# Kernel tuning notes

Measured on AMD Instinct MI355X. Metric: run time of the kernel, lower is better.

Reference implementation:

```python
"""One inference step of a hybrid diffusion / flow-matching backbone (DEPTH layers).

Each layer runs two parallel token mixers on one adaLN-modulated RMS-normalised input:
  A) FNet Fourier mixing over 4 channel groups (real part of the orthonormal DFT over positions x group
     channels; latent positions are the 2-D grid rows x GRID_W columns), then a linear map;
  B) bidirectional Mamba-2 SSD with grouped B/C heads, centred depthwise conv on x/B/C, chunked scans
     (one per direction, separate dt / A parameters, summed), SiLU(z) gate and gated RMSNorm,
     then a branch projection.
The branches are merged with per-channel sigmoid gates and one output projection, followed by an
adaLN-modulated squared-ReLU MLP. Residuals are gated by the adaLN gates. One final RMSNorm.

Context tokens are an un-noised prefix: same weights, modulated by c_ctx, reading only context.
Latent SSD scans start from the cached final context scan state of the same direction.

Inputs:
  x_prompt        (BATCH, SEQ, D_MODEL)            context tokens of new requests
  x_sample        (DEC_BATCH, DEC_SEQ, D_MODEL)    noisy latent tokens (grid DEC_SEQ//GRID_W x GRID_W)
  state_ssm_fwd   (DEC_BATCH, DEPTH, N_HEADS, HEAD_DIM, D_STATE)  cached final forward context scan state
  state_ssm_bwd   (DEC_BATCH, DEPTH, N_HEADS, HEAD_DIM, D_STATE)  cached final backward context scan state
  c               (DEC_BATCH, D_MODEL)             conditioning vector of the latent requests
  c_ctx           (D_MODEL,)                       learned context modulation vector
  weights (stacked with leading DEPTH axis)
Output tuple:
  (y_prompt      (BATCH, SEQ, D_MODEL),
   y_sample      (DEC_BATCH, DEC_SEQ, D_MODEL),
   new_state_fwd (BATCH, DEPTH, N_HEADS, HEAD_DIM, D_STATE),
   new_state_bwd (BATCH, DEPTH, N_HEADS, HEAD_DIM, D_STATE))
"""
import jax, jax.numpy as jnp
from jax import lax
import numpy as np

D_MODEL = 1024
BATCH = 32
SEQ = 256
DEPTH = 1
DEC_BATCH = 2
DEC_SEQ = 2048

GRID_W = 64
F_GROUPS = 4
F_GROUP_W = D_MODEL // 4
F_WIDTH = F_GROUPS * F_GROUP_W
D_INNER = 2 * D_MODEL
HEAD_DIM = 64
N_HEADS = D_INNER // HEAD_DIM
N_BC_GROUPS = 4
HEADS_PER_GROUP = N_HEADS // N_BC_GROUPS
D_STATE = 128
CONV_W = 5
CHUNK = 128
D_FF = 4 * D_MODEL
N_BRANCH = 2
N_MOD = 6
D_XBC = D_INNER + 2 * N_BC_GROUPS * D_STATE
D_IN_PROJ = F_WIDTH + D_INNER + D_XBC + 2 * N_HEADS + N_BRANCH * D_MODEL
SPLITS = (F_WIDTH, F_WIDTH + D_INNER, F_WIDTH + D_INNER + D_XBC,
          F_WIDTH + D_INNER + D_XBC + 2 * N_HEADS)
EPS = 1e-6


def rmsnorm(x, g):
    xf = x.astype(jnp.float32)
    y = xf * lax.rsqrt(jnp.mean(xf * xf, axis=-1, keepdims=True) + EPS)
    return (y * g.astype(jnp.float32)).astype(x.dtype)


def dwconv_centred(u, w, b):
    y = lax.conv_general_dilated(
        u, w[:, None, :].astype(u.dtype), window_strides=(1,),
        padding=[(CONV_W // 2, CONV_W // 2)],
        dimension_numbers=('NWC', 'WIO', 'NWC'), feature_group_count=u.shape[-1])
    return y + b.astype(u.dtype)


def fourier_mix(u, grid):
    b, l, _ = u.shape
    uf = u.astype(jnp.float32).reshape(b, l, F_GROUPS, F_GROUP_W)
    if grid:
        rows = l // GRID_W
        uf = uf.reshape(b, rows, GRID_W, F_GROUPS, F_GROUP_W)
        y = jnp.fft.fftn(uf, axes=(1, 2, 4), norm="ortho").real
    else:
        y = jnp.fft.fftn(uf, axes=(1, 3), norm="ortho").real
    return y.reshape(b, l, F_WIDTH).astype(u.dtype)


def ssd_scan(xh, dt, A, Bm, Cm, h0):
    """Chunked Mamba-2 SSD. xh (b,l,H,P), dt (b,l,H), A (H,), Bm/Cm (b,l,G,N), h0 (b,H,P,N); float32."""
    b, l = xh.shape[:2]
    nc = l // CHUNK
    G, R = N_BC_GROUPS, HEADS_PER_GROUP
    x = xh.reshape(b, nc, CHUNK, G, R, HEAD_DIM)
    dtc = dt.reshape(b, nc, CHUNK, G, R)
    acum = jnp.cumsum(dtc * A.reshape(G, R), axis=2)
    xdt = x * dtc[..., None]
    Bc = Bm.reshape(b, nc, CHUNK, G, D_STATE)
    Cc = Cm.reshape(b, nc, CHUNK, G, D_STATE)
    seg = acum[:, :, :, None] - acum[:, :, None, :]
    lower = jnp.tril(jnp.ones((CHUNK, CHUNK), dtype=bool))[:, :, None, None]
    Lmat = jnp.exp(jnp.where(lower, seg, -jnp.inf))
    cb = jnp.einsum('bcign,bcjgn->bcijg', Cc, Bc)
    y_diag = jnp.einsum('bcijg,bcijgr,bcjgrp->bcigrp', cb, Lmat, xdt)
    decay = jnp.exp(acum[:, :, -1:] - acum)
    states = jnp.einsum('bcjgn,bcjgr,bcjgrp->bcgrpn', Bc, decay, xdt)
    chunk_decay = jnp.exp(acum[:, :, -1])

    def step(h, inp):
        s, dcy = inp
        return h * dcy[..., None, None] + s, h

    h0g = h0.reshape(b, G, R, HEAD_DIM, D_STATE)
    h_fin, h_enter = lax.scan(step, h0g, (jnp.moveaxis(states, 1, 0), jnp.moveaxis(chunk_decay, 1, 0)))
    h_enter = jnp.moveaxis(h_enter, 0, 1)
    y_off = jnp.einsum('bcign,bcgrpn,bcigr->bcigrp', Cc, h_enter, jnp.exp(acum))
    y = (y_diag + y_off).reshape(b, l, N_HEADS, HEAD_DIM)
    return y, h_fin.reshape(b, N_HEADS, HEAD_DIM, D_STATE)


def ssd_mixer(z, xbc, dt_raw, h_f0, h_b0, conv_w, conv_b, dt_bias, A_log, D_skip, norm_g):
    f32 = jnp.float32
    b, l, _ = xbc.shape
    xbc = jax.nn.silu(dwconv_centred(xbc, conv_w, conv_b))
    xs, Bm, Cm = jnp.split(xbc, [D_INNER, D_INNER + N_BC_GROUPS * D_STATE], axis=-1)
    xh = xs.astype(f32).reshape(b, l, N_HEADS, HEAD_DIM)
    Bm = Bm.astype(f32).reshape(b, l, N_BC_GROUPS, D_STATE)
    Cm = Cm.astype(f32).reshape(b, l, N_BC_GROUPS, D_STATE)
    dt = jax.nn.softplus(dt_raw.astype(f32).reshape(b, l, 2, N_HEADS) + dt_bias.astype(f32))
    A = -jnp.exp(A_log.astype(f32))
    y_f, h_f = ssd_scan(xh, dt[:, :, 0], A[0], Bm, Cm, h_f0.astype(f32))
    flip = lambda t: jnp.flip(t, axis=1)
    y_b, h_b = ssd_scan(flip(xh), flip(dt[:, :, 1]), A[1], flip(Bm), flip(Cm), h_b0.astype(f32))
    y = y_f + flip(y_b) + xh * D_skip.astype(f32)[:, None]
    y = y.reshape(b, l, D_INNER) * jax.nn.silu(z.astype(f32))
    return rmsnorm(y, norm_g).astype(z.dtype), h_f, h_b


def layer(x, mod, h_f0, h_b0, grid, norm1_g, w_in, w_fourier, conv_w, conv_b, dt_bias, A_log,
          D_skip, ssd_norm_g, w_ssd_out, w_out, norm2_g, w_ff1, w_ff2):
    shift1, scale1, gate1, shift2, scale2, gate2 = [mod[:, k][:, None] for k in range(N_MOD)]
    h = rmsnorm(x, norm1_g) * (1 + scale1) + shift1
    proj = h @ w_in
    u_f, z, xbc, dt_raw, gates = jnp.split(proj, list(SPLITS), axis=-1)
    y_f = fourier_mix(u_f, grid) @ w_fourier
    y_s, h_f, h_b = ssd_mixer(z, xbc, dt_raw, h_f0, h_b0, conv_w, conv_b, dt_bias, A_log,
                              D_skip, ssd_norm_g)
    y_s = y_s @ w_ssd_out
    g_f, g_s = jnp.split(jax.nn.sigmoid(gates), N_BRANCH, axis=-1)
    x = x + gate1 * ((g_f * y_f + g_s * y_s) @ w_out)
    h2 = rmsnorm(x, norm2_g) * (1 + scale2) + shift2
    x = x + gate2 * (jnp.square(jax.nn.relu(h2 @ w_ff1)) @ w_ff2)
    return x, h_f, h_b


def setup_inputs(seed: int = 0) -> dict:
    key = jax.random.key(seed)
    ks = jax.random.split(key, 32)
    f32 = jnp.float32
    nrm = lambda k, shape, s: jax.random.normal(k, shape, f32) * s
    dt0 = jnp.exp(jax.random.uniform(ks[10], (DEPTH, 2, N_HEADS), f32, np.log(1e-3), np.log(1e-1)))
    return {
        "x_prompt": nrm(ks[0], (BATCH, SEQ, D_MODEL), 1.0),
        "x_sample": nrm(ks[1], (DEC_BATCH, DEC_SEQ, D_MODEL), 1.0),
        "state_ssm_fwd": nrm(ks[2], (DEC_BATCH, DEPTH, N_HEADS, HEAD_DIM, D_STATE), 0.1),
        "state_ssm_bwd": nrm(ks[3], (DEC_BATCH, DEPTH, N_HEADS, HEAD_DIM, D_STATE), 0.1),
        "c": nrm(ks[4], (DEC_BATCH, D_MODEL), 1.0),
        "c_ctx": nrm(ks[5], (D_MODEL,), 1.0),
        "w_mod": nrm(ks[6], (DEPTH, D_MODEL, N_MOD * D_MODEL), D_MODEL ** -0.5),
        "b_mod": nrm(ks[7], (DEPTH, N_MOD * D_MODEL), 0.02),
        "norm1_g": 1.0 + nrm(ks[8], (DEPTH, D_MODEL), 0.02),
        "w_in": nrm(ks[9], (DEPTH, D_MODEL, D_IN_PROJ), D_MODEL ** -0.5),
        "w_fourier": nrm(ks[11], (DEPTH, F_WIDTH, D_MODEL), F_WIDTH ** -0.5),
        "conv_w": nrm(ks[12], (DEPTH, CONV_W, D_XBC), CONV_W ** -0.5),
        "conv_b": nrm(ks[13], (DEPTH, D_XBC), 0.02),
        "dt_bias": dt0 + jnp.log(-jnp.expm1(-dt0)),
        "A_log": jnp.log(jax.random.uniform(ks[14], (DEPTH, 2, N_HEADS), f32, 1.0, 16.0)),
        "D_skip": 1.0 + nrm(ks[15], (DEPTH, N_HEADS), 0.1),
        "ssd_norm_g": 1.0 + nrm(ks[16], (DEPTH, D_INNER), 0.02),
        "w_ssd_out": nrm(ks[17], (DEPTH, D_INNER, D_MODEL), D_INNER ** -0.5),
        "w_out": nrm(ks[18], (DEPTH, D_MODEL, D_MODEL), D_MODEL ** -0.5),
        "norm2_g": 1.0 + nrm(ks[19], (DEPTH, D_MODEL), 0.02),
        "w_ff1": nrm(ks[20], (DEPTH, D_MODEL, D_FF), D_MODEL ** -0.5),
        "w_ff2": nrm(ks[21], (DEPTH, D_FF, D_MODEL), D_FF ** -0.5),
        "final_norm_g": 1.0 + nrm(ks[22], (D_MODEL,), 0.02),
    }


def reference(x_prompt, x_sample, state_ssm_fwd, state_ssm_bwd, c, c_ctx, w_mod, b_mod, norm1_g,
              w_in, w_fourier, conv_w, conv_b, dt_bias, A_log, D_skip, ssd_norm_g, w_ssd_out,
              w_out, norm2_g, w_ff1, w_ff2, final_norm_g):
    bp = x_prompt.shape[0]
    xp, xs = x_prompt, x_sample
    zeros = jnp.zeros((bp, N_HEADS, HEAD_DIM, D_STATE), jnp.float32)
    new_f, new_b = [], []
    for i in range(DEPTH):
        mod_ctx = (jax.nn.silu(c_ctx)[None] @ w_mod[i] + b_mod[i]).reshape(1, N_MOD, D_MODEL)
        mod_lat = (jax.nn.silu(c) @ w_mod[i] + b_mod[i]).reshape(c.shape[0], N_MOD, D_MODEL)
        lw = (norm1_g[i], w_in[i], w_fourier[i], conv_w[i], conv_b[i], dt_bias[i], A_log[i],
              D_skip[i], ssd_norm_g[i], w_ssd_out[i], w_out[i], norm2_g[i], w_ff1[i], w_ff2[i])
        xp, hf, hb = layer(xp, mod_ctx, zeros, zeros, False, *lw)
        new_f.append(hf.astype(x_prompt.dtype))
        new_b.append(hb.astype(x_prompt.dtype))
        xs, _, _ = layer(xs, mod_lat, state_ssm_fwd[:, i], state_ssm_bwd[:, i], True, *lw)
    y_prompt = rmsnorm(xp, final_norm_g)
    y_sample = rmsnorm(xs, final_norm_g)
    new_state_fwd = jnp.stack(new_f, axis=1)
    new_state_bwd = jnp.stack(new_b, axis=1)
    return (y_prompt, y_sample, new_state_fwd, new_state_bwd)
```

## Files before the change

kernel.hip:

```cpp
#include <hip/hip_runtime.h>
#include <hip/hip_cooperative_groups.h>
#include <cstdio>
#include <cstdint>
namespace cg = cooperative_groups;

#ifndef PHMASK
#define PHMASK 0xFFFF
#endif
#define PH_ON(n) ((PHMASK >> (n)) & 1)
#ifndef REPEAT_PH
#define REPEAT_PH -1
#endif
#ifndef ONE_LAUNCH
#define ONE_LAUNCH 1
#endif

typedef unsigned short bf16_t;
typedef short bf16x8 __attribute__((ext_vector_type(8)));
typedef float f32x16 __attribute__((ext_vector_type(16)));

#define NT 512
constexpr int T = 12288, TP = 8192;
constexpr int NPH = 13;
constexpr size_t MiB = 1048576;
// ... 276 lines not shown
__device__ __forceinline__ void phase_norm(const Params& p, int which) {
    const int lane = tid_opaque() & 63, wid = tid_opaque() >> 6;
    const float* mod = (const float*)(p.ws + WS_MOD);
    const float* g = which == 0 ? p.in[8] : (which == 1 ? p.in[19] : p.in[22]);
    bf16_t* dst = which == 0 ? (bf16_t*)((unsigned char*)p.out + DO_H1) : (bf16_t*)(p.ws + WS_H2);
    for (int t = blockIdx.x * 8 + wid; t < T; t += gridDim.x * 8) {
        const float* src = which == 0 ? xrow(p, t) : p.out + (size_t)t * 1024;
        float4 v[4]; float ss = 0.f;
#pragma unroll
        for (int i = 0; i < 4; ++i) { v[i] = *(const float4*)(src + i * 256 + lane * 4); ss += v[i].x * v[i].x + v[i].y * v[i].y + v[i].z * v[i].z + v[i].w * v[i].w; }
#pragma unroll
        for (int o = 32; o > 0; o >>= 1) ss += __shfl_xor(ss, o);
        const float rstd = rsqrtf(ss * (1.f / 1024.f) + 1e-6f);
        if (which == 2) {
#pragma unroll
            for (int i = 0; i < 4; ++i) { const int c = i * 256 + lane * 4; const float4 gg = *(const float4*)(g + c);
                float4 o; o.x = v[i].x * rstd * gg.x; o.y = v[i].y * rstd * gg.y; o.z = v[i].z * rstd * gg.z; o.w = v[i].w * rstd * gg.w;
                *(float4*)(p.out + (size_t)t * 1024 + c) = o; }
        } else {
            const float* mrow = mod + modidx(t) * 6144 + (which == 0 ? 0 : 3072);
#pragma unroll
            for (int i = 0; i < 4; ++i) { const int c = i * 256 + lane * 4; const float4 gg = *(const float4*)(g + c);
                const float4 sh = *(const float4*)(mrow + c), sc = *(const float4*)(mrow + 1024 + c);
                const float o0 = v[i].x * rstd * gg.x * (1.f + sc.x) + sh.x, o1 = v[i].y * rstd * gg.y * (1.f + sc.y) + sh.y;
                const float o2 = v[i].z * rstd * gg.z * (1.f + sc.z) + sh.z, o3 = v[i].w * rstd * gg.w * (1.f + sc.w) + sh.w;
                *(uint2*)(dst + (size_t)t * 1024 + c) = make_uint2(pk2(o0, o1), pk2(o2, o3)); }
        }
    }
}

__device__ __forceinline__ void phase_inproj(const Params& p, unsigned char* lds) {
    const bf16_t* h1 = (const bf16_t*)((unsigned char*)p.out + DO_H1);
    const bf16_t* W = (const bf16_t*)(p.ws + WS_WIN);
    bf16_t* uf = (bf16_t*)((unsigned char*)p.out + DO_UF);
    bf16_t* zs = (bf16_t*)(p.ws + WS_ZS);
    bf16_t* xbc = (bf16_t*)(p.ws + WS_XBC);
    float* dtb = (float*)(p.ws + WS_DTB);
    bf16_t* gates = (bf16_t*)((unsigned char*)p.out + DO_GATES);
    const float* dt_bias = p.in[13];
    auto epi = [&](const f32x16& a, int rb, int cb, int lane) {
        if (cb >= 8256) return;
        if (cb >= 6144 && cb < 6208) {
            const int j = cb - 6144 + (lane & 31); const float bias = dt_bias[j];
#pragma unroll
            for (int r = 0; r < 16; ++r) { const float x = a[r] + bias; dtb[(size_t)(rb + (r & 3) + 8 * (r >> 2)) * 64 + j] = x > 20.f ? x : log1pf(__expf(x)); }
        } else {
            bf16_t* dst; int ld, c0; bool sg = false;
            if (cb < 1024) { dst = uf; ld = 1024; c0 = cb; }
            else if (cb < 3072) { dst = zs; ld = 2048; c0 = cb - 1024; }
            else if (cb < 6144) { dst = xbc; ld = 3072; c0 = cb - 3072; }
            else { dst = gates; ld = 2048; c0 = cb - 6208; sg = true; }
            bf16_t* dp = dst + (size_t)rb * ld + c0 + (lane & 31);
            if (sg) {
#pragma unroll
                for (int r = 0; r < 16; ++r) dp[(size_t)((r & 3) + 8 * (r >> 2)) * ld] = f2bf(sigmf(a[r]));
            } else {
#pragma unroll
                for (int r = 0; r < 16; ++r) dp[(size_t)((r & 3) + 8 * (r >> 2)) * ld] = f2bf(a[r]);
            }
        }
    };
    for_tiles(48, 32, [&](int mt, int nt) {
        f32x16 acc[2][4]; zero_acc<2, 4>(acc);
        gemm_mainloop<2, 64, 4>(acc, h1 + (size_t)mt * 256 * 1024, 1024, W + (size_t)nt * 256 * 1024, 1024, 1024, lds);
        const int lane = tid_opaque() & 63, wid = tid_opaque() >> 6, wr = wid >> 1, wc = wid & 1;
#pragma unroll
        for (int mi = 0; mi < 2; ++mi)
#pragma unroll
            for (int ni = 0; ni < 4; ++ni)
                epi(acc[mi][ni], mt * 256 + wr * 64 + mi * 32 + 4 * (lane >> 5), __builtin_amdgcn_readfirstlane(nt * 256 + wc * 128 + ni * 32), lane);
    });
    for (int mt = (int)gridDim.x - 1 - (int)blockIdx.x; mt < 48; mt += gridDim.x) {
        f32x16 acc[2][2]; zero_acc<2>(acc);
        gemm_mainloop<2>(acc, h1 + (size_t)mt * 256 * 1024, 1024, W + (size_t)8192 * 1024, 1024, 1024, lds);
        const int lane = tid_opaque() & 63, wid = tid_opaque() >> 6, wr = wid >> 1, wc = wid & 1;
#pragma unroll
        for (int mi = 0; mi < 2; ++mi)
#pragma unroll
            for (int ni = 0; ni < 2; ++ni)
                epi(acc[mi][ni], mt * 256 + wr * 64 + mi * 32 + 4 * (lane >> 5), __builtin_amdgcn_readfirstlane(8192 + wc * 64 + ni * 32), lane);
    }
}

__device__ __forceinline__ void conv_item(const Params& p, int item, unsigned char* lds) {
    const int tid = tid_opaque();
    const int q = item / 48, sl = item % 48;
    const int sstart = q < 64 ? (q >> 1) * 256 : TP + ((q - 64) >> 4) * 2048;
    const int send = sstart + (q < 64 ? 256 : 2048);
    const int t0 = q * 128;
    const bf16_t* xbc = (const bf16_t*)(p.ws + WS_XBC);
    bf16_t* sIn = (bf16_t*)lds;
    bf16_t* sOut = (bf16_t*)(lds + 132 * 144);
    float* sW = (float*)(lds + 132 * 144 + 128 * 144);
    __syncthreads();
    for (int idx = tid; idx < 132 * 8; idx += NT) { const int row = idx >> 3, v = idx & 7; const int t = t0 - 2 + row;
        uint4 val = make_uint4(0, 0, 0, 0);
        if (t >= sstart && t < send) val = *(const uint4*)(xbc + (size_t)t * 3072 + sl * 64 + v * 8);
        *(uint4*)(sIn + row * 72 + v * 8) = val; }
    if (tid < 320) sW[tid] = p.in[11][(tid >> 6) * 3072 + sl * 64 + (tid & 63)];
    else if (tid < 384) sW[tid] = p.in[12][sl * 64 + (tid - 320)];
    __syncthreads();
    {
        const int j = tid >> 2, c0 = (tid & 3) * 16;
        float o[16];
#pragma unroll
        for (int c = 0; c < 16; ++c) o[c] = sW[320 + c0 + c];
#pragma unroll
        for (int k = 0; k < 5; ++k) {
            const uint4 a = *(const uint4*)(sIn + (j + k) * 72 + c0), b = *(const uint4*)(sIn + (j + k) * 72 + c0 + 8);
            const unsigned w[8] = {a.x, a.y, a.z, a.w, b.x, b.y, b.z, b.w};
#pragma unroll
            for (int u = 0; u < 8; ++u) { o[2 * u] += sW[k * 64 + c0 + 2 * u] * __uint_as_float(w[u] << 16); o[2 * u + 1] += sW[k * 64 + c0 + 2 * u + 1] * __uint_as_float(w[u] & 0xffff0000u); }
        }
        unsigned pk[8];
#pragma unroll
        for (int u = 0; u < 8; ++u) pk[u] = pk2(siluf(o[2 * u]), siluf(o[2 * u + 1]));
        *(uint4*)(sOut + j * 72 + c0) = make_uint4(pk[0], pk[1], pk[2], pk[3]);
        *(uint4*)(sOut + j * 72 + c0 + 8) = make_uint4(pk[4], pk[5], pk[6], pk[7]);
    }
    __syncthreads();
    if (sl >= 32) {
        const int s2 = sl - 32, isC = s2 >= 8, g = (s2 & 7) >> 1, nh = s2 & 1;
        bf16_t* dst = (bf16_t*)(p.ws + (isC ? WS_CM : WS_BM)) + (size_t)(q * 4 + g) * 128 * 128 + nh * 64;
#pragma unroll
        for (int i = 0; i < 2; ++i) { const int idx = tid + i * NT, j = idx >> 3, v = idx & 7; *(uint4*)(dst + (size_t)j * 128 + v * 8) = *(const uint4*)(sOut + j * 72 + v * 8); }
    }
    if (sl < 40) {
        bf16_t* dst;
        if (sl < 32) dst = (bf16_t*)(p.ws + WS_XT) + (size_t)(q * 32 + sl) * 64 * 128;
        else { const int s2 = sl - 32; dst = (bf16_t*)(p.ws + WS_BT) + (size_t)(q * 4 + (s2 >> 1)) * 128 * 128 + (size_t)(s2 & 1) * 64 * 128; }
        const int ch = tid >> 3, jv = tid & 7;
#pragma unroll
        for (int i = 0; i < 2; ++i) { const int j0 = jv * 8 + i * 64; unsigned pk[4];
#pragma unroll
            for (int u = 0; u < 4; ++u) pk[u] = (unsigned)sOut[(j0 + 2 * u) * 72 + ch] | ((unsigned)sOut[(j0 + 2 * u + 1) * 72 + ch] << 16);
            *(uint4*)(dst + (size_t)ch * 128 + j0) = make_uint4(pk[0], pk[1], pk[2], pk[3]); }
    }
}

__device__ __forceinline__ void phase_conv_f1(const Params& p, unsigned char* lds) {
    const bf16_t* csc = (const bf16_t*)(p.ws + WS_CSC);
    const bf16_t* uf = (const bf16_t*)((unsigned char*)p.out + DO_UF);
    (void)csc; (void)uf;
    for (int item = blockIdx.x; item < 96 * 48; item += gridDim.x) conv_item(p, item, lds);
}

__device__ __forceinline__ void phase_f1(const Params& p, unsigned char* lds) {
    const bf16_t* csc = (const bf16_t*)(p.ws + WS_CSC);
    const bf16_t* uf = (const bf16_t*)((unsigned char*)p.out + DO_UF);
    bf16_t* z1p = (bf16_t*)(p.ws + WS_Z1P);
    bf16_t* z1s = (bf16_t*)(p.ws + WS_Z1S);
    for (int id = blockIdx.x; id < 768; id += gridDim.x) {
        const int g = id / 192, rem = id % 192, mt = rem / 96, nt = rem % 96;
        f32x16 acc[2][2]; zero_acc<2>(acc);
        gemm_mainloop<2>(acc, csc + (size_t)mt * 256 * 256, 256, uf + (size_t)nt * 128 * 1024 + g * 256, 1024, 256, lds);
        for_each_acc<2>(acc, 0, nt * 128, [&](int chp, int t, float& v) {
            if (t < TP) { const int b = t >> 8, l = t & 255; z1p[((size_t)(b * 4 + g) * 256 + chp) * 512 + mt * 256 + l] = f2bf(v); }
            else { const int ts = t - TP, b = ts >> 11, l = ts & 2047; z1s[((size_t)(b * 4 + g) * 256 + chp) * 4096 + mt * 2048 + l] = f2bf(v); }
        });
    }
}

__device__ __forceinline__ void phase_f2(const Params& p, unsigned char* lds) {
    const bf16_t* a256 = (const bf16_t*)(p.ws + WS_A256);
    const bf16_t* apos = (const bf16_t*)((unsigned char*)p.out + DO_APOS);
    const bf16_t* z1p = (const bf16_t*)(p.ws + WS_Z1P);
    const bf16_t* z1s = (const bf16_t*)(p.ws + WS_Z1S);
    bf16_t* yfm = (bf16_t*)(p.ws + WS_YFM);
    for (int id = blockIdx.x; id < 512; id += gridDim.x) {
        if (id < 256) {
            const int bg = id >> 5, rem = id & 31, mt = rem >> 1, nt = rem & 1;
            f32x16 acc[1][2]; zero_acc<1>(acc);
            gemm_mainloop<1, 128>(acc, apos + (size_t)mt * 128 * 4096, 4096, z1s + (size_t)(bg * 256 + nt * 128) * 4096, 4096, 4096, lds);
            const int b = bg >> 2, g = bg & 3;
            for_each_acc<1>(acc, mt * 128, nt * 128, [&](int lp, int chp, float& v) { yfm[(size_t)(TP + b * 2048 + lp) * 1024 + g * 256 + chp] = f2bf(v); });
        } else {
            const int i2 = id - 256, bg = i2 >> 1, nt = i2 & 1;
            f32x16 acc[2][2]; zero_acc<2>(acc);
            gemm_mainloop<2>(acc, a256, 512, z1p + (size_t)(bg * 256 + nt * 128) * 512, 512, 512, lds);
            const int b = bg >> 2, g = bg & 3;
            for_each_acc<2>(acc, 0, nt * 128, [&](int lp, int chp, float& v) { yfm[(size_t)(b * 256 + lp) * 1024 + g * 256 + chp] = f2bf(v); });
        }
    }
}

__device__ __forceinline__ void ssd_item(const Params& p, int seq, int h, int mode, unsigned char* lds) {
    const int tid = tid_opaque(), lane = tid & 63, wid = tid >> 6;
    const bool samp = seq >= 32;
    const int nc = samp ? 16 : 2;
    const int q0 = samp ? 64 + (seq - 32) * 16 : seq * 2;
    const int g = h >> 3;
    unsigned char* sC = lds;
    unsigned char* sB = lds + 34816;
    unsigned char* sX = lds + 69632;
    unsigned char* sH = lds + 87040;
    unsigned char* sXw = lds + 104448;
    float* sCum = (float*)(lds + 121856);
    float* sDt = sCum + 128;
    const bf16_t* gXT = (const bf16_t*)(p.ws + WS_XT);
    const bf16_t* gCM = (const bf16_t*)(p.ws + WS_CM);
    const bf16_t* gBM = (const bf16_t*)(p.ws + WS_BM);
    const bf16_t* gBT = (const bf16_t*)(p.ws + WS_BT);
    const float* dtb = (const float*)(p.ws + WS_DTB);
    bf16_t* yssd = (mode == 1) ? (bf16_t*)(p.ws + WS_YSB2) - (size_t)TP * 2048 : (bf16_t*)(p.ws + WS_YSSD);
    const float Dh = p.in[15][h];
    const int npass = mode == 2 ? 2 : 1;
    const int wr = wid >> 1, wc = wid & 1;
    const int wp = wid >> 2, wn = wid & 3;
    const int l31o = lane & 31;

#pragma unroll 1
    for (int pass = 0; pass < npass; ++pass) {
        const int dir = mode == 2 ? 1 - pass : mode;
        const bool rmw = (mode == 2 && pass == 1);
        const float Aneg = -__expf(p.in[14][dir * 32 + h]);
        f32x16 hacc;
        if (samp) {
            const float* st = p.in[2 + dir] + (size_t)((seq - 32) * 32 + h) * 8192;
#pragma unroll
            for (int r = 0; r < 16; ++r) hacc[r] = st[(wp * 32 + rowmap(r, lane)) * 128 + wn * 32 + l31o];
        } else {
#pragma unroll
            for (int r = 0; r < 16; ++r) hacc[r] = 0.f;
        }
#pragma unroll 1
        for (int step = 0; step < nc; ++step) {
            int ln = lane; asm volatile("" : "+v"(ln));
// ... 31 lines not shown
            if (rmw) {
#pragma unroll
                for (int r = 0; r < 16; ++r) yprev[r] = bf2f(yp[(size_t)(wr * 32 + rowmap(r, ln)) * 2048]);
            }
            const uint4 rx0 = *(const uint4*)(srcX + goff), rx1 = *(const uint4*)(srcX + goff + 32 * 128);
            *(uint4*)(sX + soff) = rx0; *(uint4*)(sX + soff + 32 * 272) = rx1;
#pragma unroll
            for (int r = 0; r < 16; ++r) *(bf16_t*)(sH + (wp * 32 + rowmap(r, ln)) * 272 + (wn * 32 + l31) * 2) = f2bf(hacc[r]);
            __syncthreads();
            const float cend = dir == 0 ? sCum[127] : sCum[0];
            {
                float wj[8];
#pragma unroll
                for (int u = 0; u < 8; ++u) wj[u] = __expf(cend - sCum[lv * 8 + u]) * sDt[lv * 8 + u];
#define XW(w, a, b) pk2(__uint_as_float((w) << 16) * wj[a], __uint_as_float((w) & 0xffff0000u) * wj[b])
                *(uint4*)(sXw + soff) = make_uint4(XW(rx0.x, 0, 1), XW(rx0.y, 2, 3), XW(rx0.z, 4, 5), XW(rx0.w, 6, 7));
                *(uint4*)(sXw + soff + 32 * 272) = make_uint4(XW(rx1.x, 0, 1), XW(rx1.y, 2, 3), XW(rx1.z, 4, 5), XW(rx1.w, 6, 7));
#undef XW
            }
            f32x16 cb0, cb1, yo;
#pragma unroll
            for (int r = 0; r < 16; ++r) { cb0[r] = 0.f; cb1[r] = 0.f; yo[r] = 0.f; }
#pragma unroll 2
            for (int ks = 0; ks < 8; ++ks) {
                const int ko = ks * 32 + lh * 16;
                const bf16x8 a = *(const bf16x8*)(sC + (wr * 32 + l31) * 272 + ko);
                const bf16x8 b0 = *(const bf16x8*)(sB + (wc * 64 + l31) * 272 + ko);
                const bf16x8 b1 = *(const bf16x8*)(sB + (wc * 64 + 32 + l31) * 272 + ko);
                const bf16x8 bh = *(const bf16x8*)(sH + (wc * 32 + l31) * 272 + ko);
                cb0 = __builtin_amdgcn_mfma_f32_32x32x16_bf16(a, b0, cb0, 0, 0, 0);
                cb1 = __builtin_amdgcn_mfma_f32_32x32x16_bf16(a, b1, cb1, 0, 0, 0);
                yo = __builtin_amdgcn_mfma_f32_32x32x16_bf16(a, bh, yo, 0, 0, 0);
            }
            {
                const int j0 = wc * 64 + l31, j1 = j0 + 32;
                const float cj0 = sCum[j0], cj1 = sCum[j1], dj0 = sDt[j0], dj1 = sDt[j1];
#pragma unroll
                for (int r = 0; r < 16; ++r) {
                    const int i = wr * 32 + rowmap(r, ln); const float ci = sCum[i];
                    const bool v0 = dir == 0 ? (j0 <= i) : (j0 >= i), v1 = dir == 0 ? (j1 <= i) : (j1 >= i);
                    float m0 = v0 ? cb0[r] * __expf(ci - cj0) * dj0 : 0.f;
                    float m1 = v1 ? cb1[r] * __expf(ci - cj1) * dj1 : 0.f;
                    if (dir == 0) { if (i == j0) m0 += Dh; if (i == j1) m1 += Dh; }
                    cb0[r] = m0; cb1[r] = m1;
                    yo[r] *= __expf(ci);
                }
            }
            __syncthreads();
            {
                const int j0 = wc * 64 + l31;
#pragma unroll
                for (int r = 0; r < 16; ++r) { const int i = wr * 32 + rowmap(r, ln);
                    *(bf16_t*)(sB + i * 272 + j0 * 2) = f2bf(cb0[r]); *(bf16_t*)(sB + i * 272 + (j0 + 32) * 2) = f2bf(cb1[r]); }
                *(uint4*)(sC + soff) = rbt0; *(uint4*)(sC + soff + 32 * 272) = rbt1; *(uint4*)(sC + soff + 64 * 272) = rbt2; *(uint4*)(sC + soff + 96 * 272) = rbt3;
            }
            __syncthreads();
            const float cdec = __expf(cend);
#pragma unroll
            for (int r = 0; r < 16; ++r) hacc[r] *= cdec;
#pragma unroll 2
            for (int ks = 0; ks < 8; ++ks) {
                const int ko = ks * 32 + lh * 16;
                const bf16x8 am = *(const bf16x8*)(sB + (wr * 32 + l31) * 272 + ko);
                const bf16x8 bx = *(const bf16x8*)(sX + (wc * 32 + l31) * 272 + ko);
                yo = __builtin_amdgcn_mfma_f32_32x32x16_bf16(am, bx, yo, 0, 0, 0);
                const bf16x8 ax = *(const bf16x8*)(sXw + (wp * 32 + l31) * 272 + ko);
                const bf16x8 bb = *(const bf16x8*)(sC + (wn * 32 + l31) * 272 + ko);
                hacc = __builtin_amdgcn_mfma_f32_32x32x16_bf16(ax, bb, hacc, 0, 0, 0);
            }
            {
#pragma unroll
                for (int r = 0; r < 16; ++r) { const int i = wr * 32 + rowmap(r, ln); yp[(size_t)i * 2048] = f2bf(yo[r] + yprev[r]); }
            }
            __syncthreads();
        }
        if (!samp) {
            float* dst = p.out + (size_t)T * 1024 + (size_t)dir * 8388608 + (size_t)(seq * 32 + h) * 8192;
#pragma unroll
            for (int r = 0; r < 16; ++r) dst[(wp * 32 + rowmap(r, lane)) * 128 + wn * 32 + l31o] = hacc[r];
        }
    }
}

__device__ __forceinline__ void phase_ssd(const Params& p, unsigned char* lds) {
    const int G = gridDim.x, b = blockIdx.x;
    const bool bal = (G == 256);
    const int nunits = bal ? (b < 128 ? 3 : 6) : (1152 - b + G - 1) / G;
#pragma unroll 1
    for (int k = 0; k < nunits; ++k) {
        int v;
        if (bal) v = (b < 128) ? (k == 0 ? b : 128 + 2 * b + (k - 1)) : 128 + 256 + (b - 128) * 6 + k;
        else v = b + k * G;
        int seq, h, mode;
        if (v < 128) { seq = 32 + (v >> 6); h = v & 31; mode = (v >> 5) & 1; }
        else { const int pi = v - 128; seq = pi >> 5; h = pi & 31; mode = 2; }
        ssd_item(p, seq, h, mode, lds);
    }
}

__device__ __forceinline__ void phase_combine(const Params& p) {
    const int lane = tid_opaque() & 63, wid = tid_opaque() >> 6;
    bf16_t* yssd = (bf16_t*)(p.ws + WS_YSSD);
    const bf16_t* zs = (const bf16_t*)(p.ws + WS_ZS);
    const bf16_t* ysb2 = (const bf16_t*)(p.ws + WS_YSB2);
    const float* g = p.in[16];
    for (int t = blockIdx.x * 8 + wid; t < T; t += gridDim.x * 8) {
        float y[32]; float ss = 0.f;
#pragma unroll
        for (int i = 0; i < 4; ++i) { const int c = i * 512 + lane * 8;
            const uint4 a = *(const uint4*)(yssd + (size_t)t * 2048 + c), b = *(const uint4*)(zs + (size_t)t * 2048 + c);
            uint4 a2 = make_uint4(0u, 0u, 0u, 0u);
            if (t >= TP) a2 = *(const uint4*)(ysb2 + (size_t)(t - TP) * 2048 + c);
            const unsigned aw[4] = {a.x, a.y, a.z, a.w}, bw[4] = {b.x, b.y, b.z, b.w}, cw[4] = {a2.x, a2.y, a2.z, a2.w};
#pragma unroll
            for (int u = 0; u < 4; ++u) { const float y0 = (__uint_as_float(aw[u] << 16) + __uint_as_float(cw[u] << 16)) * siluf(__uint_as_float(bw[u] << 16)), y1 = (__uint_as_float(aw[u] & 0xffff0000u) + __uint_as_float(cw[u] & 0xffff0000u)) * siluf(__uint_as_float(bw[u] & 0xffff0000u));
                y[i * 8 + 2 * u] = y0; y[i * 8 + 2 * u + 1] = y1; ss += y0 * y0 + y1 * y1; } }
#pragma unroll
        for (int o = 32; o > 0; o >>= 1) ss += __shfl_xor(ss, o);
        const float rstd = rsqrtf(ss * (1.f / 2048.f) + 1e-6f);
#pragma unroll
        for (int i = 0; i < 4; ++i) { const int c = i * 512 + lane * 8; const float4 g0 = *(const float4*)(g + c), g1 = *(const float4*)(g + c + 4);
            *(uint4*)(yssd + (size_t)t * 2048 + c) = make_uint4(pk2(y[i * 8] * rstd * g0.x, y[i * 8 + 1] * rstd * g0.y), pk2(y[i * 8 + 2] * rstd * g0.z, y[i * 8 + 3] * rstd * g0.w),
                                                                pk2(y[i * 8 + 4] * rstd * g1.x, y[i * 8 + 5] * rstd * g1.y), pk2(y[i * 8 + 6] * rstd * g1.z, y[i * 8 + 7] * rstd * g1.w)); }
    }
}

__device__ __forceinline__ void phase_merge(const Params& p, unsigned char* lds) {
    const bf16_t* yfm = (const bf16_t*)(p.ws + WS_YFM);
    const bf16_t* ys = (const bf16_t*)(p.ws + WS_YSSD);
    const bf16_t* wf = (const bf16_t*)(p.ws + WS_WF);
    const bf16_t* wso = (const bf16_t*)(p.ws + WS_WSO);
    const bf16_t* gates = (const bf16_t*)((unsigned char*)p.out + DO_GATES);
    bf16_t* m = (bf16_t*)(p.ws + WS_M);
    for_tiles(96, 8, [&](int mt, int nt) {
        f32x16 acc[1][2], part[1][2]; zero_acc<1>(acc);
        gemm_mainloop<1, 128>(acc, yfm + (size_t)mt * 128 * 1024, 1024, wf + (size_t)nt * 128 * 1024, 1024, 1024, lds);
        for_each_acc<1>(acc, mt * 128, nt * 128, [&](int row, int col, float& v) { v *= bf2f(gates[(size_t)row * 2048 + col]); });
#pragma unroll
        for (int ni = 0; ni < 2; ++ni) part[0][ni] = acc[0][ni];
        zero_acc<1>(acc);
        gemm_mainloop<1, 128>(acc, ys + (size_t)mt * 128 * 2048, 2048, wso + (size_t)nt * 128 * 2048, 2048, 2048, lds);
        {
            const int lane = tid_opaque() & 63, wid = tid_opaque() >> 6, wr = wid >> 1, wc = wid & 1;
#pragma unroll
            for (int ni = 0; ni < 2; ++ni) { const int col = nt * 128 + wc * 64 + ni * 32 + (lane & 31); const int rb = mt * 128 + wr * 32 + 4 * (lane >> 5);
#pragma unroll
                for (int r = 0; r < 16; ++r) { const int row = rb + (r & 3) + 8 * (r >> 2);
                    const float v = part[0][ni][r] + acc[0][ni][r] * bf2f(gates[(size_t)row * 2048 + 1024 + col]);
                    m[(size_t)row * 1024 + col] = f2bf(v); } }
        }
    });
}

__device__ __forceinline__ void phase_out(const Params& p, unsigned char* lds) {
    const bf16_t* m = (const bf16_t*)(p.ws + WS_M);
    const bf16_t* wo = (const bf16_t*)(p.ws + WS_WO);
    const float* mod = (const float*)(p.ws + WS_MOD);
    for_tiles(96, 8, [&](int mt, int nt) {
        f32x16 acc[1][2]; zero_acc<1>(acc);
        gemm_mainloop<1, 128>(acc, m + (size_t)mt * 128 * 1024, 1024, wo + (size_t)nt * 128 * 1024, 1024, 1024, lds);
        for_each_acc<1>(acc, mt * 128, nt * 128, [&](int row, int col, float& v) {
            p.out[(size_t)row * 1024 + col] = xrow(p, row)[col] + mod[modidx(row) * 6144 + 2048 + col] * v; });
    });
}

__device__ __forceinline__ void phase_ff1(const Params& p, unsigned char* lds) {
    const bf16_t* h2 = (const bf16_t*)(p.ws + WS_H2);
    const bf16_t* w1 = (const bf16_t*)(p.ws + WS_W1);
    bf16_t* f = (bf16_t*)(p.ws + WS_F);
    for_tiles(48, 16, [&](int mt, int nt) {
        f32x16 acc[2][4]; zero_acc<2, 4>(acc);
        gemm_mainloop<2, 64, 4>(acc, h2 + (size_t)mt * 256 * 1024, 1024, w1 + (size_t)nt * 256 * 1024, 1024, 1024, lds);
        for_each_acc<2, 4>(acc, mt * 256, nt * 256, [&](int row, int col, float& v) { const float r = v > 0.f ? v : 0.f; f[(size_t)row * 4096 + col] = f2bf(r * r); });
    });
}

__device__ __forceinline__ void phase_ff2(const Params& p, unsigned char* lds) {
    const bf16_t* f = (const bf16_t*)(p.ws + WS_F);
    const bf16_t* w2 = (const bf16_t*)(p.ws + WS_W2);
    const float* mod = (const float*)(p.ws + WS_MOD);
// ... 60 lines not shown
```

Baseline: 1.439 ms.

## Fuse bidirectional prompt SSD into per-chunk steps and prefetch conv inputs

Adds a software prefetch for the depthwise conv phase: the next item's global loads are issued into registers while the current item computes. It also replaces the per-mode prompt SSD work items with a fused ssd_prompt_item. That item processes both chunks of a 256-token prompt sequence in three combined steps that compute the forward and backward intra-chunk terms and the state accumulations together, sharing the C·B products. The SSD load balance changes: blocks 0-127 now do only latent items and blocks 128-255 do 8 prompt heads each. The aim is to remove redundant loads and recomputation across the scan directions and hide conv load latency, at the cost of more registers and a different work split.

```diff
diff --git a/kernel.hip b/kernel.hip
--- a/kernel.hip
+++ b/kernel.hip
@@ -382,23 +382,33 @@
     }
 }
 
-__device__ __forceinline__ void conv_item(const Params& p, int item, unsigned char* lds) {
-    const int tid = tid_opaque();
+struct ConvPre { uint4 v0, v1, v2; float w; };
+__device__ __forceinline__ void conv_prefetch(const Params& p, int item, int tid, ConvPre& r) {
     const int q = item / 48, sl = item % 48;
     const int sstart = q < 64 ? (q >> 1) * 256 : TP + ((q - 64) >> 4) * 2048;
     const int send = sstart + (q < 64 ? 256 : 2048);
     const int t0 = q * 128;
     const bf16_t* xbc = (const bf16_t*)(p.ws + WS_XBC);
+    r.v0 = r.v1 = r.v2 = make_uint4(0, 0, 0, 0); r.w = 0.f;
+    { const int idx = tid, row = idx >> 3, v = idx & 7; const int t = t0 - 2 + row; if (t >= sstart && t < send) r.v0 = *(const uint4*)(xbc + (size_t)t * 3072 + sl * 64 + v * 8); }
+    { const int idx = tid + NT, row = idx >> 3, v = idx & 7; const int t = t0 - 2 + row; if (t >= sstart && t < send) r.v1 = *(const uint4*)(xbc + (size_t)t * 3072 + sl * 64 + v * 8); }
+    { const int idx = tid + 2 * NT, row = idx >> 3, v = idx & 7; const int t = t0 - 2 + row; if (idx < 132 * 8 && t >= sstart && t < send) r.v2 = *(const uint4*)(xbc + (size_t)t * 3072 + sl * 64 + v * 8); }
+    if (tid < 320) r.w = p.in[11][(tid >> 6) * 3072 + sl * 64 + (tid & 63)];
+    else if (tid < 384) r.w = p.in[12][sl * 64 + (tid - 320)];
+}
+
+__device__ __forceinline__ void conv_item(const Params& p, int item, int next_item, ConvPre& pre, unsigned char* lds) {
+    const int tid = tid_opaque();
+    const int q = item / 48, sl = item % 48;
     bf16_t* sIn = (bf16_t*)lds;
     bf16_t* sOut = (bf16_t*)(lds + 132 * 144);
     float* sW = (float*)(lds + 132 * 144 + 128 * 144);
     __syncthreads();
-    for (int idx = tid; idx < 132 * 8; idx += NT) { const int row = idx >> 3, v = idx & 7; const int t = t0 - 2 + row;
-        uint4 val = make_uint4(0, 0, 0, 0);
-        if (t >= sstart && t < send) val = *(const uint4*)(xbc + (size_t)t * 3072 + sl * 64 + v * 8);
-        *(uint4*)(sIn + row * 72 + v * 8) = val; }
-    if (tid < 320) sW[tid] = p.in[11][(tid >> 6) * 3072 + sl * 64 + (tid & 63)];
-    else if (tid < 384) sW[tid] = p.in[12][sl * 64 + (tid - 320)];
+    { const int idx = tid; *(uint4*)(sIn + (idx >> 3) * 72 + (idx & 7) * 8) = pre.v0; }
+    { const int idx = tid + NT; *(uint4*)(sIn + (idx >> 3) * 72 + (idx & 7) * 8) = pre.v1; }
+    { const int idx = tid + 2 * NT; if (idx < 132 * 8) *(uint4*)(sIn + (idx >> 3) * 72 + (idx & 7) * 8) = pre.v2; }
+    if (tid < 384) sW[tid] = pre.w;
+    if (next_item >= 0) conv_prefetch(p, next_item, tid, pre);
     __syncthreads();
     {
         const int j = tid >> 2, c0 = (tid & 3) * 16;
@@ -442,7 +452,14 @@
     const bf16_t* csc = (const bf16_t*)(p.ws + WS_CSC);
     const bf16_t* uf = (const bf16_t*)((unsigned char*)p.out + DO_UF);
     (void)csc; (void)uf;
-    for (int item = blockIdx.x; item < 96 * 48; item += gridDim.x) conv_item(p, item, lds);
+    ConvPre pre;
+    int item = blockIdx.x;
+    if (item < 96 * 48) conv_prefetch(p, item, tid_opaque(), pre);
+#pragma unroll 1
+    for (; item < 96 * 48; item += gridDim.x) {
+        const int nxt = item + (int)gridDim.x;
+        conv_item(p, item, nxt < 96 * 48 ? nxt : -1, pre, lds);
+    }
 }
 
 __device__ __forceinline__ void phase_f1(const Params& p, unsigned char* lds) {
@@ -640,20 +657,183 @@
     }
 }
 
+template <bool ALPHA, bool BETA>
+__device__ __forceinline__ void ssd_cstep(const Params& p, unsigned char* lds, int q, int h, float AnegF, float AnegB, float Dh,
+                                          const f32x16& enter, int enterDir, bool scaleB, f32x16& accF, f32x16& accB, float& piF) {
+    const int tid = tid_opaque(), lane = tid & 63, wid = tid >> 6;
+    const int g = h >> 3, t0 = q * 128;
+    unsigned char* sC = lds;
+    unsigned char* sB = lds + 34816;
+    unsigned char* sX = lds + 69632;
+    unsigned char* sH = lds + 87040;
+    unsigned char* sXwF = lds + 104448;
+    unsigned char* sXwB = lds + 121856;
+    float* sCumF = (float*)(lds + 139264);
+    float* sCumB = sCumF + 128;
+    float* sDtF = sCumF + 256;
+    float* sDtB = sCumF + 384;
+    const bf16_t* srcC = (const bf16_t*)(p.ws + WS_CM) + (size_t)(q * 4 + g) * 16384;
+    const bf16_t* srcB = (const bf16_t*)(p.ws + WS_BM) + (size_t)(q * 4 + g) * 16384;
+    const bf16_t* srcBT = (const bf16_t*)(p.ws + WS_BT) + (size_t)(q * 4 + g) * 16384;
+    const bf16_t* srcX = (const bf16_t*)(p.ws + WS_XT) + (size_t)(q * 32 + h) * 8192;
+    const float* dtb = (const float*)(p.ws + WS_DTB);
+    bf16_t* yssd = (bf16_t*)(p.ws + WS_YSSD);
+    const int wr = wid >> 1, wc = wid & 1, wp = wid >> 2, wn = wid & 3;
+    const int l31 = lane & 31, lh = lane >> 5;
+    if (wid == 0) {
+        const float f0 = dtb[(size_t)(t0 + 2 * lane) * 64 + h], f1 = dtb[(size_t)(t0 + 2 * lane + 1) * 64 + h];
+        const float b0 = dtb[(size_t)(t0 + 2 * lane) * 64 + 32 + h], b1 = dtb[(size_t)(t0 + 2 * lane + 1) * 64 + 32 + h];
+        const float af0 = f0 * AnegF, af1 = f1 * AnegF, ab0 = b0 * AnegB, ab1 = b1 * AnegB;
+        float sf = af0 + af1, sb = ab0 + ab1;
+        const float sf0 = sf, sb0 = sb;
+#pragma unroll
+        for (int o = 1; o < 64; o <<= 1) { const float nf = __shfl_up(sf, o), nb = __shfl_up(sb, o); if (lane >= o) { sf += nf; sb += nb; } }
+        const float totb = __shfl(sb, 63);
+        const float exf = sf - sf0, exb = sb - sb0;
+        sCumF[2 * lane] = exf + af0; sCumF[2 * lane + 1] = exf + af0 + af1;
+        sCumB[2 * lane] = totb - exb; sCumB[2 * lane + 1] = totb - exb - ab0;
+        sDtF[2 * lane] = f0; sDtF[2 * lane + 1] = f1; sDtB[2 * lane] = b0; sDtB[2 * lane + 1] = b1;
+    }
+    const int lrow = tid >> 4, lv = tid & 15;
+    const int goff = lrow * 128 + lv * 8, soff = lrow * 272 + lv * 16;
+    if (BETA) {
+#pragma unroll
+        for (int i = 0; i < 4; ++i) {
+            *(uint4*)(sC + soff + i * 32 * 272) = *(const uint4*)(srcC + goff + i * 32 * 128);
+            *(uint4*)(sB + soff + i * 32 * 272) = *(const uint4*)(srcB + goff + i * 32 * 128); }
+    }
+    uint4 rbt0 = make_uint4(0, 0, 0, 0), rbt1 = rbt0, rbt2 = rbt0, rbt3 = rbt0;
+    if (ALPHA) {
+        rbt0 = *(const uint4*)(srcBT + goff); rbt1 = *(const uint4*)(srcBT + goff + 32 * 128);
+        rbt2 = *(const uint4*)(srcBT + goff + 64 * 128); rbt3 = *(const uint4*)(srcBT + goff + 96 * 128);
+        if (!BETA) { *(uint4*)(sC + soff) = rbt0; *(uint4*)(sC + soff + 32 * 272) = rbt1; *(uint4*)(sC + soff + 64 * 272) = rbt2; *(uint4*)(sC + soff + 96 * 272) = rbt3; }
+    }
+    const uint4 rx0 = *(const uint4*)(srcX + goff), rx1 = *(const uint4*)(srcX + goff + 32 * 128);
+    if (BETA) {
+        *(uint4*)(sX + soff) = rx0; *(uint4*)(sX + soff + 32 * 272) = rx1;
+#pragma unroll
+        for (int r = 0; r < 16; ++r) *(bf16_t*)(sH + (wp * 32 + rowmap(r, lane)) * 272 + (wn * 32 + l31) * 2) = f2bf(enter[r]);
+    }
+    __syncthreads();
+    const float pF = __expf(sCumF[127]), pB = __expf(sCumB[0]);
+    if (ALPHA) {
+        float wf[8], wb[8];
+#pragma unroll
+        for (int u = 0; u < 8; ++u) { wf[u] = __expf(sCumF[127] - sCumF[lv * 8 + u]) * sDtF[lv * 8 + u]; wb[u] = __expf(sCumB[0] - sCumB[lv * 8 + u]) * sDtB[lv * 8 + u]; }
+#define XWF(w, a, b) pk2(__uint_as_float((w) << 16) * wf[a], __uint_as_float((w) & 0xffff0000u) * wf[b])
+#define XWB(w, a, b) pk2(__uint_as_float((w) << 16) * wb[a], __uint_as_float((w) & 0xffff0000u) * wb[b])
+        *(uint4*)(sXwF + soff) = make_uint4(XWF(rx0.x, 0, 1), XWF(rx0.y, 2, 3), XWF(rx0.z, 4, 5), XWF(rx0.w, 6, 7));
+        *(uint4*)(sXwF + soff + 32 * 272) = make_uint4(XWF(rx1.x, 0, 1), XWF(rx1.y, 2, 3), XWF(rx1.z, 4, 5), XWF(rx1.w, 6, 7));
+        *(uint4*)(sXwB + soff) = make_uint4(XWB(rx0.x, 0, 1), XWB(rx0.y, 2, 3), XWB(rx0.z, 4, 5), XWB(rx0.w, 6, 7));
+        *(uint4*)(sXwB + soff + 32 * 272) = make_uint4(XWB(rx1.x, 0, 1), XWB(rx1.y, 2, 3), XWB(rx1.z, 4, 5), XWB(rx1.w, 6, 7));
+#undef XWF
+#undef XWB
+    }
+    f32x16 yo;
+#pragma unroll
+    for (int r = 0; r < 16; ++r) yo[r] = 0.f;
+    if (BETA) {
+        f32x16 cb0, cb1;
+#pragma unroll
+        for (int r = 0; r < 16; ++r) { cb0[r] = 0.f; cb1[r] = 0.f; }
+#pragma unroll 2
+        for (int ks = 0; ks < 8; ++ks) {
+            const int ko = ks * 32 + lh * 16;
+            const bf16x8 a = *(const bf16x8*)(sC + (wr * 32 + l31) * 272 + ko);
+            const bf16x8 b0 = *(const bf16x8*)(sB + (wc * 64 + l31) * 272 + ko);
+            const bf16x8 b1 = *(const bf16x8*)(sB + (wc * 64 + 32 + l31) * 272 + ko);
+            const bf16x8 bh = *(const bf16x8*)(sH + (wc * 32 + l31) * 272 + ko);
+            cb0 = __builtin_amdgcn_mfma_f32_32x32x16_bf16(a, b0, cb0, 0, 0, 0);
+            cb1 = __builtin_amdgcn_mfma_f32_32x32x16_bf16(a, b1, cb1, 0, 0, 0);
+            yo = __builtin_amdgcn_mfma_f32_32x32x16_bf16(a, bh, yo, 0, 0, 0);
+        }
+        {
+            const int j0 = wc * 64 + l31, j1 = j0 + 32;
+            const float fj0 = sCumF[j0], fj1 = sCumF[j1], bj0 = sCumB[j0], bj1 = sCumB[j1];
+            const float df0 = sDtF[j0], df1 = sDtF[j1], db0 = sDtB[j0], db1 = sDtB[j1];
+            const float* sCe = enterDir == 0 ? sCumF : sCumB;
+#pragma unroll
+            for (int r = 0; r < 16; ++r) {
+                const int i = wr * 32 + rowmap(r, lane); const float fi = sCumF[i], bi = sCumB[i];
+                const float e0 = j0 <= i ? __expf(fi - fj0) * df0 : 0.f, g0 = j0 >= i ? __expf(bi - bj0) * db0 : 0.f;
+                const float e1 = j1 <= i ? __expf(fi - fj1) * df1 : 0.f, g1 = j1 >= i ? __expf(bi - bj1) * db1 : 0.f;
+                float m0 = cb0[r] * (e0 + g0), m1 = cb1[r] * (e1 + g1);
+                if (i == j0) m0 += Dh;
+                if (i == j1) m1 += Dh;
+                cb0[r] = m0; cb1[r] = m1;
+                yo[r] *= __expf(sCe[i]);
+            }
+        }
+        __syncthreads();
+        {
+            const int j0 = wc * 64 + l31;
+#pragma unroll
+            for (int r = 0; r < 16; ++r) { const int i = wr * 32 + rowmap(r, lane);
+                *(bf16_t*)(sB + i * 272 + j0 * 2) = f2bf(cb0[r]); *(bf16_t*)(sB + i * 272 + (j0 + 32) * 2) = f2bf(cb1[r]); }
+            if (ALPHA) { *(uint4*)(sC + soff) = rbt0; *(uint4*)(sC + soff + 32 * 272) = rbt1; *(uint4*)(sC + soff + 64 * 272) = rbt2; *(uint4*)(sC + soff + 96 * 272) = rbt3; }
+        }
+    }
+    __syncthreads();
+    if (ALPHA) {
+        if (scaleB) {
+#pragma unroll
+            for (int r = 0; r < 16; ++r) accB[r] *= pB;
+        }
+    }
+#pragma unroll 2
+    for (int ks = 0; ks < 8; ++ks) {
+        const int ko = ks * 32 + lh * 16;
+        if (BETA) {
+            const bf16x8 am = *(const bf16x8*)(sB + (wr * 32 + l31) * 272 + ko);
+            const bf16x8 bx = *(const bf16x8*)(sX + (wc * 32 + l31) * 272 + ko);
+            yo = __builtin_amdgcn_mfma_f32_32x32x16_bf16(am, bx, yo, 0, 0, 0);
+        }
+        if (ALPHA) {
+            const bf16x8 bb = *(const bf16x8*)(sC + (wn * 32 + l31) * 272 + ko);
+            const bf16x8 axf = *(const bf16x8*)(sXwF + (wp * 32 + l31) * 272 + ko);
+            const bf16x8 axb = *(const bf16x8*)(sXwB + (wp * 32 + l31) * 272 + ko);
+            accF = __builtin_amdgcn_mfma_f32_32x32x16_bf16(axf, bb, accF, 0, 0, 0);
+            accB = __builtin_amdgcn_mfma_f32_32x32x16_bf16(axb, bb, accB, 0, 0, 0);
+        }
+    }
+    if (BETA) {
+        bf16_t* yp = yssd + (size_t)t0 * 2048 + h * 64 + wc * 32 + l31;
+#pragma unroll
+        for (int r = 0; r < 16; ++r) { const int i = wr * 32 + rowmap(r, lane); yp[(size_t)i * 2048] = f2bf(yo[r]); }
+    }
+    piF = pF;
+    __syncthreads();
+}
+
+__device__ __forceinline__ void ssd_prompt_item(const Params& p, int seq, int h, unsigned char* lds) {
+    const int lane = tid_opaque() & 63, wid = tid_opaque() >> 6, wp = wid >> 2, wn = wid & 3, l31 = lane & 31;
+    const float AnegF = -__expf(p.in[14][h]), AnegB = -__expf(p.in[14][32 + h]), Dh = p.in[15][h];
+    const int q0 = seq * 2;
+    f32x16 SF1, SB, SF0, zero;
+#pragma unroll
+    for (int r = 0; r < 16; ++r) { SF1[r] = 0.f; SB[r] = 0.f; SF0[r] = 0.f; zero[r] = 0.f; }
+    float piF1 = 1.f, piF0 = 1.f;
+    ssd_cstep<true, false>(p, lds, q0 + 1, h, AnegF, AnegB, Dh, zero, 0, false, SF1, SB, piF1);
+    ssd_cstep<true, true>(p, lds, q0, h, AnegF, AnegB, Dh, SB, 1, true, SF0, SB, piF0);
+    {
+        float* dstF = p.out + (size_t)T * 1024 + (size_t)(seq * 32 + h) * 8192;
+        float* dstB = dstF + 8388608;
+#pragma unroll
+        for (int r = 0; r < 16; ++r) { const int o = (wp * 32 + rowmap(r, lane)) * 128 + wn * 32 + l31; dstF[o] = SF0[r] * piF1 + SF1[r]; dstB[o] = SB[r]; }
+    }
+    ssd_cstep<false, true>(p, lds, q0 + 1, h, AnegF, AnegB, Dh, SF0, 0, false, SF1, SB, piF0);
+}
+
 __device__ __forceinline__ void phase_ssd(const Params& p, unsigned char* lds) {
     const int G = gridDim.x, b = blockIdx.x;
     const bool bal = (G == 256);
-    const int nunits = bal ? (b < 128 ? 3 : 6) : (1152 - b + G - 1) / G;
+    if (!bal || b < 128) {
 #pragma unroll 1
-    for (int k = 0; k < nunits; ++k) {
-        int v;
-        if (bal) v = (b < 128) ? (k == 0 ? b : 128 + 2 * b + (k - 1)) : 128 + 256 + (b - 128) * 6 + k;
-        else v = b + k * G;
-        int seq, h, mode;
-        if (v < 128) { seq = 32 + (v >> 6); h = v & 31; mode = (v >> 5) & 1; }
-        else { const int pi = v - 128; seq = pi >> 5; h = pi & 31; mode = 2; }
-        ssd_item(p, seq, h, mode, lds);
-    }
+        for (int v = b; v < 128; v += G) ssd_item(p, 32 + (v >> 6), v & 31, (v >> 5) & 1, lds);
+    }
+    const int p0 = bal ? (b < 128 ? 1024 : (b - 128) * 8) : b, pstep = bal ? 1 : G, pend = bal ? (b < 128 ? 1024 : (b - 128) * 8 + 8) : 1024;
+#pragma unroll 1
+    for (int pi = p0; pi < pend; pi += pstep) ssd_prompt_item(p, pi >> 5, pi & 31, lds);
 }
 
 __device__ __forceinline__ void phase_combine(const Params& p) {
```

New measurement: 1.380 ms. -4.1%, faster.
